# Optimization experiments

Hardware: AMD Instinct MI355X
Metric: run time of the kernel (lower is better)

The kernel has to match this reference:

```python
"""Hybrid bidirectional encoder layer (Hymba-style parallel head groups) applied to two request batches with shared weights.

Inputs : x_prompt (BATCH, SEQ, D_MODEL), x_sample (DEC_BATCH, DEC_SEQ, D_MODEL), plus all layer weights.
Outputs: (y_prompt (BATCH, SEQ, D_MODEL), y_sample (DEC_BATCH, DEC_SEQ, D_MODEL)).

Per layer: h = RMSNorm(x); one combined input projection whose columns are split into
  [S5 input u | MLA query latent | MLA kv latent | MLA shared rotary key];
  head group A: bidirectional S5 diagonal complex SSM (groups of 16 channels, 64-dim state each) + GLU;
  head group B: multi-head latent attention with decoupled rotary key, dense bidirectional;
  each group output RMS-normalised, concatenated, one output projection, residual add;
  then RMSNorm -> gated MLP with centred depthwise conv (width 3) -> residual add.
Final RMSNorm.
"""
import math
import jax
import jax.numpy as jnp
from jax import lax


D_MODEL = 4096
BATCH = 2
SEQ = 8192
DEPTH = 1
DEC_BATCH = 2
DEC_SEQ = 4096

MIX_WIDTH = D_MODEL
SSM_WIDTH = MIX_WIDTH // 2
SSM_GROUP = 16
SSM_GROUPS = SSM_WIDTH // SSM_GROUP
SSM_STATE = 64
ATTN_WIDTH = MIX_WIDTH - SSM_WIDTH
V_HEAD_DIM = 128
N_HEADS = ATTN_WIDTH // V_HEAD_DIM
QK_NOPE_DIM = 128
QK_ROPE_DIM = 64
Q_LORA_RANK = 896
KV_LORA_RANK = 512
IN_COLS = SSM_WIDTH + Q_LORA_RANK + KV_LORA_RANK + QK_ROPE_DIM
D_FF = 11008
CONV_WIDTH = 3
Q_BLOCK = 128
ROPE_THETA = 10000.0
EPS = 1e-6


def rms_norm(x, g):
    xf = x.astype(jnp.float32)
    xf = xf * lax.rsqrt(jnp.mean(xf * xf, axis=-1, keepdims=True) + EPS)
    return (xf * g.astype(jnp.float32)).astype(x.dtype)


def rope_tables(length):
    inv = 1.0 / (ROPE_THETA ** (jnp.arange(0, QK_ROPE_DIM, 2, dtype=jnp.float32) / QK_ROPE_DIM))
    ang = jnp.arange(length, dtype=jnp.float32)[:, None] * inv[None, :]
    return jnp.cos(ang)[:, None, :], jnp.sin(ang)[:, None, :]


def apply_rope(x, cos, sin):
    xf = x.astype(jnp.float32)
    half = QK_ROPE_DIM // 2
    x1, x2 = xf[..., :half], xf[..., half:]
    return jnp.concatenate([x1 * cos - x2 * sin, x2 * cos + x1 * sin], axis=-1).astype(x.dtype)


def _ssm_combine(earlier, later):
    a_i, b_i = earlier
    a_j, b_j = later
    return a_j * a_i, a_j * b_i + b_j


def s5_mixer(u, a_re, a_im, b_re, b_im, c_re, c_im, log_dt, d_skip, glu_w):
    bsz, length, _ = u.shape
    uf = u.astype(jnp.float32).reshape(bsz, length, SSM_GROUPS, SSM_GROUP)
    lam = lax.complex(a_re.astype(jnp.float32), a_im.astype(jnp.float32))
    dt = jnp.exp(log_dt.astype(jnp.float32))[..., None]
    abar = jnp.exp(lam * dt)
    bmat = lax.complex(b_re.astype(jnp.float32), b_im.astype(jnp.float32))
    bbar = ((abar - 1.0) / lam)[..., None] * bmat
    cmat = lax.complex(c_re.astype(jnp.float32), c_im.astype(jnp.float32))
    uc = uf.astype(jnp.complex64)
    y = d_skip.astype(jnp.float32) * uf
    for direction in range(2):
        bu = jnp.einsum('blgh,gph->blgp', uc, bbar[direction])
        a_el = jnp.broadcast_to(abar[direction], bu.shape)
        _, states = lax.associative_scan(_ssm_combine, (a_el, bu), reverse=(direction == 1), axis=1)
        y = y + jnp.real(jnp.einsum('blgp,ghp->blgh', states, cmat[direction]))
    y = y.reshape(bsz, length, SSM_WIDTH).astype(u.dtype)
    g = jax.nn.gelu(y)
    return g * jax.nn.sigmoid(g @ glu_w)


def mla_mixer(q_lat, kv_lat, k_rope_raw, q_norm_g, w_q_up, kv_norm_g, w_kv_up):
    bsz, length, _ = q_lat.shape
    q = (rms_norm(q_lat, q_norm_g) @ w_q_up).reshape(bsz, length, N_HEADS, QK_NOPE_DIM + QK_ROPE_DIM)
    kv = (rms_norm(kv_lat, kv_norm_g) @ w_kv_up).reshape(bsz, length, N_HEADS, QK_NOPE_DIM + V_HEAD_DIM)
    cos, sin = rope_tables(length)
    q_nope = q[..., :QK_NOPE_DIM]
    q_rope = apply_rope(q[..., QK_NOPE_DIM:], cos, sin)
    k_nope = kv[..., :QK_NOPE_DIM]
    v = kv[..., QK_NOPE_DIM:]
    k_rope = apply_rope(k_rope_raw[:, :, None, :], cos, sin)[:, :, 0, :]
    qb = min(Q_BLOCK, length)
    nb = length // qb
    qn_blocks = q_nope.reshape(bsz, nb, qb, N_HEADS, QK_NOPE_DIM).swapaxes(0, 1)
    qr_blocks = q_rope.reshape(bsz, nb, qb, N_HEADS, QK_ROPE_DIM).swapaxes(0, 1)
    scale = (QK_NOPE_DIM + QK_ROPE_DIM) ** -0.5

    def attend(blk):
        qn, qr = blk
        s = jnp.einsum('bqhd,bkhd->bhqk', qn, k_nope) + jnp.einsum('bqhr,bkr->bhqk', qr, k_rope)
        p = jax.nn.softmax(s.astype(jnp.float32) * scale, axis=-1).astype(v.dtype)
        return jnp.einsum('bhqk,bkhd->bqhd', p, v)

    out = lax.map(attend, (qn_blocks, qr_blocks))
    return out.swapaxes(0, 1).reshape(bsz, length, ATTN_WIDTH)


def conv_ffn(h, w_up, w_gate, conv_w, conv_b, w_down):
    up = h @ w_up
    pad = jnp.pad(up, ((0, 0), (1, 1), (0, 0)))
    up = pad[:, :-2] * conv_w[0] + pad[:, 1:-1] * conv_w[1] + pad[:, 2:] * conv_w[2] + conv_b
    return (jax.nn.silu(up) * (h @ w_gate)) @ w_down


def encode(x, w_in, norm_mix_g, ssm_a_re, ssm_a_im, ssm_b_re, ssm_b_im, ssm_c_re, ssm_c_im,
           ssm_log_dt, ssm_d, ssm_glu_w, q_norm_g, w_q_up, kv_norm_g, w_kv_up, ssm_out_norm_g,
           attn_out_norm_g, w_out, norm_ffn_g, w_ffn_up, w_ffn_gate, ffn_conv_w, ffn_conv_b,
           w_ffn_down, norm_final_g):
    o1 = SSM_WIDTH
    o2 = o1 + Q_LORA_RANK
    o3 = o2 + KV_LORA_RANK
    for l in range(DEPTH):
        h = rms_norm(x, norm_mix_g[l])
        proj = h @ w_in[l]
        ssm_out = s5_mixer(proj[..., :o1], ssm_a_re[l], ssm_a_im[l], ssm_b_re[l], ssm_b_im[l],
                           ssm_c_re[l], ssm_c_im[l], ssm_log_dt[l], ssm_d[l], ssm_glu_w[l])
        attn_out = mla_mixer(proj[..., o1:o2], proj[..., o2:o3], proj[..., o3:],
                             q_norm_g[l], w_q_up[l], kv_norm_g[l], w_kv_up[l])
        merged = jnp.concatenate([rms_norm(ssm_out, ssm_out_norm_g[l]),
                                  rms_norm(attn_out, attn_out_norm_g[l])], axis=-1)
        x = x + merged @ w_out[l]
        x = x + conv_ffn(rms_norm(x, norm_ffn_g[l]), w_ffn_up[l], w_ffn_gate[l],
                         ffn_conv_w[l], ffn_conv_b[l], w_ffn_down[l])
    return rms_norm(x, norm_final_g)


def setup_inputs(seed: int = 0) -> dict:
    key = jax.random.key(seed)
    ks = jax.random.split(key, 32)
    f32 = jnp.float32

    def nrm(k, shape, scale):
        return jax.random.normal(k, shape, f32) * scale

    def gain(k, shape):
        return 1.0 + 0.02 * jax.random.normal(k, shape, f32)

    a_re = -0.5 + 0.01 * jax.random.normal(ks[4], (DEPTH, 2, SSM_GROUPS, SSM_STATE), f32)
    a_im = math.pi * jnp.arange(SSM_STATE, dtype=f32) + 0.01 * jax.random.normal(ks[5], (DEPTH, 2, SSM_GROUPS, SSM_STATE), f32)
    log_dt = jax.random.uniform(ks[10], (DEPTH, 2, SSM_GROUPS), f32, math.log(0.001), math.log(0.1))
    return {
        'x_prompt': jax.random.normal(ks[0], (BATCH, SEQ, D_MODEL), f32),
        'x_sample': jax.random.normal(ks[1], (DEC_BATCH, DEC_SEQ, D_MODEL), f32),
        'w_in': nrm(ks[2], (DEPTH, D_MODEL, IN_COLS), D_MODEL ** -0.5),
        'norm_mix_g': gain(ks[3], (DEPTH, D_MODEL)),
        'ssm_a_re': a_re,
        'ssm_a_im': a_im,
        'ssm_b_re': nrm(ks[6], (DEPTH, 2, SSM_GROUPS, SSM_STATE, SSM_GROUP), (2 * SSM_GROUP) ** -0.5),
        'ssm_b_im': nrm(ks[7], (DEPTH, 2, SSM_GROUPS, SSM_STATE, SSM_GROUP), (2 * SSM_GROUP) ** -0.5),
        'ssm_c_re': nrm(ks[8], (DEPTH, 2, SSM_GROUPS, SSM_GROUP, SSM_STATE), (2 * SSM_STATE) ** -0.5),
        'ssm_c_im': nrm(ks[9], (DEPTH, 2, SSM_GROUPS, SSM_GROUP, SSM_STATE), (2 * SSM_STATE) ** -0.5),
        'ssm_log_dt': log_dt,
        'ssm_d': nrm(ks[11], (DEPTH, SSM_GROUPS, SSM_GROUP), 1.0),
        'ssm_glu_w': nrm(ks[12], (DEPTH, SSM_WIDTH, SSM_WIDTH), SSM_WIDTH ** -0.5),
        'q_norm_g': gain(ks[13], (DEPTH, Q_LORA_RANK)),
        'w_q_up': nrm(ks[14], (DEPTH, Q_LORA_RANK, N_HEADS * (QK_NOPE_DIM + QK_ROPE_DIM)), Q_LORA_RANK ** -0.5),
        'kv_norm_g': gain(ks[15], (DEPTH, KV_LORA_RANK)),
        'w_kv_up': nrm(ks[16], (DEPTH, KV_LORA_RANK, N_HEADS * (QK_NOPE_DIM + V_HEAD_DIM)), KV_LORA_RANK ** -0.5),
        'ssm_out_norm_g': gain(ks[17], (DEPTH, SSM_WIDTH)),
        'attn_out_norm_g': gain(ks[18], (DEPTH, ATTN_WIDTH)),
        'w_out': nrm(ks[19], (DEPTH, MIX_WIDTH, D_MODEL), MIX_WIDTH ** -0.5),
        'norm_ffn_g': gain(ks[20], (DEPTH, D_MODEL)),
        'w_ffn_up': nrm(ks[21], (DEPTH, D_MODEL, D_FF), D_MODEL ** -0.5),
        'w_ffn_gate': nrm(ks[22], (DEPTH, D_MODEL, D_FF), D_MODEL ** -0.5),
        'ffn_conv_w': nrm(ks[23], (DEPTH, CONV_WIDTH, D_FF), CONV_WIDTH ** -0.5),
        'ffn_conv_b': nrm(ks[24], (DEPTH, D_FF), 0.02),
        'w_ffn_down': nrm(ks[25], (DEPTH, D_FF, D_MODEL), D_FF ** -0.5),
        'norm_final_g': gain(ks[26], (D_MODEL,)),
    }


def reference(x_prompt, x_sample, w_in, norm_mix_g, ssm_a_re, ssm_a_im, ssm_b_re, ssm_b_im,
              ssm_c_re, ssm_c_im, ssm_log_dt, ssm_d, ssm_glu_w, q_norm_g, w_q_up, kv_norm_g,
              w_kv_up, ssm_out_norm_g, attn_out_norm_g, w_out, norm_ffn_g, w_ffn_up, w_ffn_gate,
              ffn_conv_w, ffn_conv_b, w_ffn_down, norm_final_g):
    y_prompt = encode(x_prompt, w_in, norm_mix_g, ssm_a_re, ssm_a_im, ssm_b_re, ssm_b_im, ssm_c_re,
                      ssm_c_im, ssm_log_dt, ssm_d, ssm_glu_w, q_norm_g, w_q_up, kv_norm_g, w_kv_up,
                      ssm_out_norm_g, attn_out_norm_g, w_out, norm_ffn_g, w_ffn_up, w_ffn_gate,
                      ffn_conv_w, ffn_conv_b, w_ffn_down, norm_final_g)
    y_sample = encode(x_sample, w_in, norm_mix_g, ssm_a_re, ssm_a_im, ssm_b_re, ssm_b_im, ssm_c_re,
                      ssm_c_im, ssm_log_dt, ssm_d, ssm_glu_w, q_norm_g, w_q_up, kv_norm_g, w_kv_up,
                      ssm_out_norm_g, attn_out_norm_g, w_out, norm_ffn_g, w_ffn_up, w_ffn_gate,
                      ffn_conv_w, ffn_conv_b, w_ffn_down, norm_final_g)
    return (y_prompt, y_sample)
```

## Files before the change

### kernel.hip

```cpp
#include <hip/hip_runtime.h>
#include <hip/hip_bf16.h>
#include <cstdio>
#include <cstdint>

namespace pg8 {
#define PG8_LAS __attribute__((address_space(3)))
typedef unsigned short bf16_t;
typedef short bf16x8 __attribute__((ext_vector_type(8)));
typedef float f32x4 __attribute__((ext_vector_type(4)));
typedef float f32x2 __attribute__((ext_vector_type(2)));
typedef unsigned u32x4 __attribute__((ext_vector_type(4)));
typedef unsigned u32x2 __attribute__((ext_vector_type(2)));
constexpr int BM = 256, BK = 64, HALF = 128, HTB = HALF * BK * 2  , STAGE_BYTES = 8 * HTB, NXCD = 8, WGM = 8;

__host__ __device__ __forceinline__ int lds_byte(int r, int c) { const int st = (r >> 4) * 2 + (c >> 5), rr = r & 15, cc = c & 31, ob = rr * 64 + cc * 2; return st * 1024 + (ob ^ (((ob >> 9) & 1) << 5)); }
__host__ __device__ __forceinline__ void stage_rc(int b, int& R, int& C) { const int st = b / 1024, sb = b % 1024, swz = sb ^ (((sb >> 9) & 1) << 5); R = (st >> 1) * 16 + swz / 64; C = (st & 1) * 32 + (swz % 64) / 2; }
__host__ __device__ __forceinline__ int perm32(int rho) { const int n = rho >> 4, i = rho & 15; return 8 * (i >> 2) + 4 * n + (i & 3); }

struct Unit { int pm, pn; };
struct Gemm { const bf16_t* A; const bf16_t* Bt; int lda, ldb, K; };

struct StaticOrder {
    int nM, nN, nwg, G, c;
    __host__ __device__ void init(int M, int N, int G_, int c_) { nM = M / BM; nN = N / BM; nwg = nM * nN; G = G_; c = c_; }
// ... 263 lines not shown
        EPI_ROWS; const int c0 = u.pn * 256 + wc * 32 + 8 * fq; const GAS float* rsp = (const GAS float*)(rstd_kv + c0); GAS bf16_t* op = (GAS bf16_t*)vt + (size_t)row0 * T + c0; LAUNDER(rsp); LAUNDER(op);
        GAS bf16_t* opp = op - 8 * fq + 16 * (fq & 1) + 4 * (fq >> 1);
#pragma unroll
        for (int bj = 0; bj < 2; ++bj) { const f32x4 r0 = *(const GAS f32x4*)(rsp + bj * 128), r1 = *(const GAS f32x4*)(rsp + bj * 128 + 4);
#pragma unroll
            for (int ai = 0; ai < 2; ++ai)
#pragma unroll
                for (int m = 0; m < 4; ++m) { const u32x4 w = pack8(acc[ai][bj][m][0] * r0, acc[ai][bj][m][1] * r1); GAS bf16_t* q_ = opp + (size_t)(ai * 128 + m * 16) * T + bj * 128;
                    *(GAS u32x2*)q_ = (u32x2){w.x, w.y}; *(GAS u32x2*)(q_ + 8) = (u32x2){w.z, w.w}; } }
    }
};
struct EpiGlu {
    static constexpr bool PERM = true, MIDK = false;
    const bf16_t* gact; bf16_t* merged; float* stA;
    __device__ __forceinline__ void midk(f32x4 (&)[2][2][4][2], const Unit&, int, int) const {}
    __device__ __forceinline__ void operator()(const f32x4 (&acc)[2][2][4][2], const Unit& u, int wr, int wc, int fr, int fq) const {
        EPI_ROWS; const int c0 = u.pn * 256 + wc * 32 + 8 * fq;
        const GAS bf16_t* gp = (const GAS bf16_t*)gact + (size_t)row0 * MIXW + c0; GAS bf16_t* op = (GAS bf16_t*)merged + (size_t)row0 * DM + c0; GAS float* sp = (GAS float*)stA + (size_t)row0 * 32 + u.pn * 4 + wc; LAUNDER(gp); LAUNDER(op); LAUNDER(sp);
#pragma unroll
        for (int ai = 0; ai < 2; ++ai)
#pragma unroll
            for (int m = 0; m < 4; ++m) { float ss = 0.f;
#pragma unroll
                for (int bj = 0; bj < 2; ++bj) {
                    const u32x4 gw = *(const GAS u32x4*)(gp + (size_t)(ai * 128 + m * 16) * MIXW + bj * 128);
                    f32x4 v0, v1; const f32x4 a0 = acc[ai][bj][m][0], a1 = acc[ai][bj][m][1];
                    v0[0] = bflo(gw.x) * sigmoidf_fast(a0[0]); v0[1] = bfhi(gw.x) * sigmoidf_fast(a0[1]); v0[2] = bflo(gw.y) * sigmoidf_fast(a0[2]); v0[3] = bfhi(gw.y) * sigmoidf_fast(a0[3]);
                    v1[0] = bflo(gw.z) * sigmoidf_fast(a1[0]); v1[1] = bfhi(gw.z) * sigmoidf_fast(a1[1]); v1[2] = bflo(gw.w) * sigmoidf_fast(a1[2]); v1[3] = bfhi(gw.w) * sigmoidf_fast(a1[3]);
                    ss += sq8(v0, v1);
                    *(GAS u32x4*)(op + (size_t)(ai * 128 + m * 16) * DM + bj * 128) = pack8(v0, v1); }
                ss = red_fq(ss); if (fq == 0) sp[(size_t)(ai * 128 + m * 16) * 32] = ss; }
    }
};
struct EpiWout {
    static constexpr bool PERM = true, MIDK = true;
    const float* xp; const float* xs; const float* r2; const float* ratio; bf16_t* x1b; float* stA;
    __device__ __forceinline__ void midk(f32x4 (&acc)[2][2][4][2], const Unit& u, int wr, int fr) const {
        EPI_ROWS; const GAS float* rp = (const GAS float*)(ratio + row0); LAUNDER(rp);
#pragma unroll
        for (int ai = 0; ai < 2; ++ai)
#pragma unroll
            for (int m = 0; m < 4; ++m) { const float rt = rp[ai * 128 + m * 16];
#pragma unroll
                for (int bj = 0; bj < 2; ++bj)
#pragma unroll
                    for (int n = 0; n < 2; ++n) acc[ai][bj][m][n] *= rt; }
    }
    __device__ __forceinline__ void operator()(const f32x4 (&acc)[2][2][4][2], const Unit& u, int wr, int wc, int fr, int fq) const {
        EPI_ROWS; const int c0 = u.pn * 256 + wc * 32 + 8 * fq; const int rowt = u.pm * 256;
        const GAS float* xin = (const GAS float*)(rowt < 16384 ? xp + (size_t)row0 * DM : xs + (size_t)(row0 - 16384) * DM) + c0;
        const GAS float* rsp = (const GAS float*)(r2 + row0); GAS bf16_t* bo = (GAS bf16_t*)x1b + (size_t)row0 * DM + c0; GAS float* sp = (GAS float*)stA + (size_t)row0 * 64 + u.pn * 4 + wc;
        LAUNDER(xin); LAUNDER(rsp); LAUNDER(bo); LAUNDER(sp);
#pragma unroll
        for (int ai = 0; ai < 2; ++ai)
#pragma unroll
            for (int m = 0; m < 4; ++m) { const float rs = rsp[ai * 128 + m * 16]; float ss = 0.f; const size_t ro = (size_t)(ai * 128 + m * 16) * DM;
#pragma unroll
                for (int bj = 0; bj < 2; ++bj) {
                    const f32x4 v0 = *(const GAS f32x4*)(xin + ro + bj * 128) + acc[ai][bj][m][0] * rs, v1 = *(const GAS f32x4*)(xin + ro + bj * 128 + 4) + acc[ai][bj][m][1] * rs;
                    ss += sq8(v0, v1);
                    *(GAS u32x4*)(bo + ro + bj * 128) = pack8(v0, v1); }
                ss = red_fq(ss); if (fq == 0) sp[(size_t)(ai * 128 + m * 16) * 64] = ss; }
    }
};
__device__ __forceinline__ float dpp_ror1(float v) { return __builtin_bit_cast(float, __builtin_amdgcn_update_dpp(0, __builtin_bit_cast(int, v), 0x121, 0xf, 0xf, false)); }
__device__ __forceinline__ float dpp_rol1(float v) { return __builtin_bit_cast(float, __builtin_amdgcn_update_dpp(0, __builtin_bit_cast(int, v), 0x12f, 0xf, 0xf, false)); }
struct EpiFfnA {
    static constexpr bool PERM = true, MIDK = false;
    const float* rstd; int row_base; bf16_t* act; bf16_t* halo_up; bf16_t* halo_gate; const float* cw; const float* cb;
    __device__ __forceinline__ void midk(f32x4 (&)[2][2][4][2], const Unit&, int, int) const {}
    __device__ __forceinline__ void operator()(const f32x4 (&acc)[2][2][4][2], const Unit& u, int wr, int wc, int fr, int fq) const {
        EPI_ROWS; const int f0 = u.pn * 128 + wc * 32 + 8 * fq;
        const GAS float* rsp = (const GAS float*)(rstd + row_base + row0); GAS bf16_t* actp = (GAS bf16_t*)act + (size_t)row0 * DFF + f0;
        const int strip0 = u.pm * 4 + wr;
        GAS bf16_t* hup_p = (GAS bf16_t*)halo_up + (size_t)strip0 * 4 * DFF + f0; GAS bf16_t* hg_p = (GAS bf16_t*)halo_gate + (size_t)strip0 * 2 * DFF + f0;
        const GAS float* cwp = (const GAS float*)(cw + f0); const GAS float* cbp = (const GAS float*)(cb + f0);
        asm volatile("" : "+v"(rsp), "+v"(actp), "+v"(hup_p), "+v"(hg_p), "+v"(cwp), "+v"(cbp));
#pragma unroll
        for (int ai = 0; ai < 2; ++ai) {
            float rs[4];
#pragma unroll
            for (int m = 0; m < 4; ++m) rs[m] = rsp[ai * 128 + m * 16];
            u32x2 keep[4];
#pragma unroll
            for (int n = 0; n < 2; ++n) {
                const f32x4 w0 = *(const GAS f32x4*)(cwp + 4 * n), w1 = *(const GAS f32x4*)(cwp + DFF + 4 * n), w2 = *(const GAS f32x4*)(cwp + 2 * DFF + 4 * n), wb = *(const GAS f32x4*)(cbp + 4 * n);
                f32x4 res[4], Uu[4];
#pragma unroll
                for (int e = 0; e < 4; ++e) {
                    float U[4], R[4], L[4];
#pragma unroll
                    for (int m = 0; m < 4; ++m) { U[m] = acc[ai][0][m][n][e] * rs[m]; R[m] = dpp_ror1(U[m]); L[m] = dpp_rol1(U[m]); Uu[m][e] = U[m]; }
#pragma unroll
                    for (int m = 0; m < 4; ++m) {
                        const float prev = (fr == 0) ? R[m > 0 ? m - 1 : 0] : R[m];
                        const float next = (fr == 15) ? L[m < 3 ? m + 1 : 3] : L[m];
                        const float cv = w0[e] * prev + w1[e] * U[m] + w2[e] * next + wb[e];
                        res[m][e] = cv * sigmoidf_fast(cv) * (acc[ai][1][m][n][e] * rs[m]);
                    }
                }
#pragma unroll
                for (int m = 0; m < 4; ++m) {
                    const bool edge = (m == 0 && fr == 0) || (m == 3 && fr == 15);
                    { u32x2 w; w.x = cvt_pk_bf16(res[m][0], res[m][1]); w.y = cvt_pk_bf16(res[m][2], res[m][3]);
                      if (n == 0) keep[m] = w; else if (!edge) *(GAS u32x4*)(actp + (size_t)(ai * 128 + m * 16) * DFF) = (u32x4){keep[m].x, keep[m].y, w.x, w.y}; }
                    if (m == 0 || m == 3) {
                        const int hs = (m == 0) ? (fr == 0 ? 0 : (fr == 1 ? 1 : -1)) : (fr == 14 ? 2 : (fr == 15 ? 3 : -1));
                        if (hs >= 0) { u32x2 w; w.x = cvt_pk_bf16(Uu[m][0], Uu[m][1]); w.y = cvt_pk_bf16(Uu[m][2], Uu[m][3]);
                            *(GAS u32x2*)(hup_p + ((size_t)(ai * 2) * 4 + hs) * DFF + 4 * n) = w;
                            if (hs == 0 || hs == 3) { const f32x4 gv = acc[ai][1][m][n] * rs[m]; u32x2 wg; wg.x = cvt_pk_bf16(gv[0], gv[1]); wg.y = cvt_pk_bf16(gv[2], gv[3]);
                                *(GAS u32x2*)(hg_p + ((size_t)(ai * 2) * 2 + (hs == 3 ? 1 : 0)) * DFF + 4 * n) = wg; } }
                    }
                }
            }
        }
    }
};
struct EpiDown {
    static constexpr bool PERM = true, MIDK = false;
// ... 282 lines not shown
        __builtin_amdgcn_s_waitcnt(0);
        unsigned nloc = b.st[0], nx = b.st[1];
        if (nloc == 0u) { xcd_barrier_complete(bar, b.x, nloc, nx); b.st[0] = nloc; b.st[1] = nx; }
        const unsigned old = xb_add(&bar[XB_XSUB(b.x)], 1u);
        const unsigned gen = old / nloc;
        if (old + 1u == (gen + 1u) * nloc) {
            __builtin_amdgcn_fence(__ATOMIC_RELEASE, "agent");
            asm volatile("s_waitcnt vmcnt(0)" ::: "memory");
            const unsigned og = xb_add(&bar[XB_TOP], 1u);
            const unsigned tg = og / nx;
            if (og + 1u == (tg + 1u) * nx) xb_add(&bar[XB_TOPGEN], 1u);
            else XB_SPIN(xb_ld(&bar[XB_TOPGEN]) == tg, bar);
            __builtin_amdgcn_fence(__ATOMIC_ACQUIRE, "agent");
            xb_add(&bar[XB_XGEN(b.x)], 1u);
            asm volatile("s_waitcnt vmcnt(0)" ::: "memory");
        } else {
            XB_SPIN(xb_ld(&bar[XB_XGEN(b.x)]) == gen, bar);
            __builtin_amdgcn_fence(__ATOMIC_ACQUIRE, "agent");
            asm volatile("s_waitcnt vmcnt(0)" ::: "memory");
        }
    }
    __syncthreads();
}

__device__ __forceinline__ float wave_sum(float v) {
#pragma unroll
    for (int o = 1; o < 64; o <<= 1) v += __shfl_xor(v, o);
    return v;
}
template <class RowMap>
__device__ __forceinline__ void transpose_item(const float* W, int K, int N, bf16* WT, const float* g1, const float* g2, int ksplit, RowMap rm, LAS float* scr, int item, int lane) {
    const int nblk = N / 64; int kb, nb;
    if ((nblk & 3) == 0) { const int w = item & 7, rest = item >> 3, q = nblk >> 2; nb = (rest % q) * 4 + (w & 3); kb = (rest / q) * 2 + (w >> 2); }
    else { kb = item / nblk; nb = item % nblk; }
    const int k0 = 64 * kb, n0 = 64 * nb;
    f32x2 wv[32];
    const GAS f32x2* wp = (const GAS f32x2*)((const GAS float*)W + (size_t)(k0 + (lane >> 5)) * N + n0) + (lane & 31);
#pragma unroll
    for (int i = 0; i < 32; ++i) wv[i] = *(const GAS f32x2*)((const GAS float*)wp + (size_t)(2 * i) * N);
    float gn[32];
#pragma unroll
    for (int i = 0; i < 32; ++i) { const int k = k0 + 2 * i + (lane >> 5); gn[i] = g1 ? (k < ksplit ? g1[k] : g2[k - ksplit]) : 1.0f; }
    const int c = lane & 7;
#pragma unroll
    for (int sub = 0; sub < 2; ++sub) {
#pragma unroll
        for (int i = 0; i < 32; ++i) { const int kk = 2 * i + (lane >> 5); scr[kk * 33 + (lane & 31)] = (sub ? wv[i].y : wv[i].x) * gn[i]; }
        LDS_WAIT(); asm volatile("" ::: "memory");
#pragma unroll
        for (int j = 0; j < 4; ++j) { const int nl = (lane >> 3) + 8 * j; const LAS float* s = scr + (8 * c) * 33 + nl;
            v4u o; o.x = pg8::cvt_pk_bf16(s[0 * 33], s[1 * 33]); o.y = pg8::cvt_pk_bf16(s[2 * 33], s[3 * 33]); o.z = pg8::cvt_pk_bf16(s[4 * 33], s[5 * 33]); o.w = pg8::cvt_pk_bf16(s[6 * 33], s[7 * 33]);
            *(GAS v4u*)(WT + (size_t)rm(n0 + 2 * nl + sub) * K + k0 + 8 * c) = o; }
        LDS_WAIT(); asm volatile("" ::: "memory");
    }
}
struct RmId  { __device__ __forceinline__ int operator()(int n) const { return n; } };
struct RmWin { __device__ __forceinline__ int operator()(int n) const { if (n < 2944) return n; if (n < 3456) return n + 128; const int i = n - 3456; return 3584 + (i < 32 ? 2 * i : 2 * (i - 32) + 1); } };
struct RmQ   { __device__ __forceinline__ int operator()(int n) const { const int r = n % 192, hb = n - r; if (r < 128) return n; const int i = r - 128; return hb + 128 + (i < 32 ? 2 * i : 2 * (i - 32) + 1); } };
struct RmKV  { __device__ __forceinline__ int operator()(int n) const { const int h = n >> 8, c = n & 255; return c < 128 ? h * 128 + c : 2048 + h * 128 + (c - 128); } };
struct RmUp  { __device__ __forceinline__ int operator()(int n) const { return (n >> 7) * 256 + (n & 127); } };
struct RmGate{ __device__ __forceinline__ int operator()(int n) const { return (n >> 7) * 256 + 128 + (n & 127); } };

__device__ __forceinline__ void sincos_d(double a, double& s, double& c) {
    const double kd = __builtin_rint(a * 0.63661977236758134308); const long k = (long)kd;
    double r = __builtin_fma(-kd, 1.57079632679489655800e+00, a); r = __builtin_fma(-kd, 6.12323399573676603587e-17, r);
    const double r2 = r * r;
    double sp = 1.0 / 6227020800.0; sp = sp * r2 - 1.0 / 39916800.0; sp = sp * r2 + 1.0 / 362880.0; sp = sp * r2 - 1.0 / 5040.0; sp = sp * r2 + 1.0 / 120.0; sp = sp * r2 - 1.0 / 6.0; sp = sp * r2 * r + r;
    double cp = 1.0 / 479001600.0; cp = cp * r2 - 1.0 / 3628800.0; cp = cp * r2 + 1.0 / 40320.0; cp = cp * r2 - 1.0 / 720.0; cp = cp * r2 + 1.0 / 24.0; cp = cp * r2 - 0.5; cp = cp * r2 + 1.0;
    const int q = (int)(k & 3);
    s = (q == 0) ? sp : (q == 1) ? cp : (q == 2) ? -sp : -cp;
    c = (q == 0) ? cp : (q == 1) ? -sp : (q == 2) ? -cp : sp;
}

__device__ __forceinline__ void ssm_weights_group(int g, const float* a_re, const float* a_im, const float* b_re, const float* b_im, const float* c_re, const float* c_im,
                                                  const float* log_dt, const float* dskip, bf16* W1t, bf16* W2t, LAS float* L, int tid) {
    LAS float* PW = L;
    LAS float* BB = PW + 2 * 17 * 64 * 2;
    LAS float* CC = BB + 2 * 64 * 16 * 2;
    LAS float* KT = CC + 2 * 16 * 64 * 2;
    for (int i = tid; i < 2 * 17 * 64; i += 512) { const int d = i / (17 * 64), e = (i / 64) % 17, p = i & 63;
        const double dt = exp((double)log_dt[d * 128 + g]); const double are = a_re[(d * 128 + g) * 64 + p], aim = a_im[(d * 128 + g) * 64 + p];
        const double mag = exp((double)e * dt * are); double s, c; sincos_d((double)e * dt * aim, s, c);
        PW[i * 2] = (float)(mag * c); PW[i * 2 + 1] = (float)(mag * s); }
    for (int i = tid; i < 2 * 64 * 16; i += 512) { const int d = i / 1024, p = (i >> 4) & 63, h = i & 15;
        const double dt = exp((double)log_dt[d * 128 + g]); const double are = a_re[(d * 128 + g) * 64 + p], aim = a_im[(d * 128 + g) * 64 + p];
        const double x = dt * are, y = dt * aim; double sy, cy, sh, ch; sincos_d(y, sy, cy); sincos_d(0.5 * y, sh, ch);
        const double em1 = expm1(x); const double re1 = em1 * cy - 2.0 * sh * sh, im1 = (em1 + 1.0) * sy;
        const double den = are * are + aim * aim; const double qre = (re1 * are + im1 * aim) / den, qim = (im1 * are - re1 * aim) / den;
        const size_t bi = ((size_t)((d * 128 + g) * 64 + p)) * 16 + h; const double br = b_re[bi], bim = b_im[bi];
        BB[i * 2] = (float)(qre * br - qim * bim); BB[i * 2 + 1] = (float)(qre * bim + qim * br); }
    for (int i = tid; i < 2 * 16 * 64; i += 512) { const int d = i / 1024, h = (i >> 6) & 15, p = i & 63; const size_t ci = ((size_t)((d * 128 + g) * 16 + h)) * 64 + p;
        CC[i * 2] = c_re[ci]; CC[i * 2 + 1] = c_im[ci]; }
    __syncthreads();
    { const int d = tid >> 8, e = (tid >> 4) & 15, h = tid & 15; float acc[16];
#pragma unroll
        for (int q = 0; q < 16; ++q) acc[q] = 0.f;
        for (int p = 0; p < 64; ++p) { const float cr = CC[((d * 16 + h) * 64 + p) * 2], ci = CC[((d * 16 + h) * 64 + p) * 2 + 1];
            const float pr = PW[((d * 17 + e) * 64 + p) * 2], pi = PW[((d * 17 + e) * 64 + p) * 2 + 1];
            const float tr = cr * pr - ci * pi, ti = cr * pi + ci * pr; const LAS f32x4* bp = (const LAS f32x4*)(BB + ((d * 64 + p) * 16) * 2);
#pragma unroll
            for (int q = 0; q < 8; ++q) { const f32x4 b = bp[q]; acc[2 * q] += tr * b[0] - ti * b[1]; acc[2 * q + 1] += tr * b[2] - ti * b[3]; } }
#pragma unroll
        for (int q = 0; q < 16; ++q) KT[((d * 16 + e) * 16 + h) * 16 + q] = acc[q]; }
    __syncthreads();
    for (int i = tid; i < 256 * 32; i += 512) { const int n = i >> 5, k0 = (i & 31) * 8; const int d = n >> 7, im = (n >> 6) & 1, p = n & 63; const int s = k0 >> 4, h0 = k0 & 15, e = d ? s : 15 - s;
        const float pr = PW[((d * 17 + e) * 64 + p) * 2], pi = PW[((d * 17 + e) * 64 + p) * 2 + 1]; float v[8];
// ... 46 lines not shown
#define PHB unsigned char* wsl = args.ws; unsigned char* outl = (unsigned char*)args.out; asm volatile("" : "+s"(wsl), "+s"(outl)); \
    int tid = wave0 * 64 + (int)__builtin_amdgcn_mbcnt_hi(~0u, __builtin_amdgcn_mbcnt_lo(~0u, 0u)); asm volatile("" : "+v"(tid)); const int lane = tid & 63, wave = wave0; \
    const int gw = vcu * NWAVES + wave, gt = vcu * (NWAVES * 64) + tid; (void)lane; (void)gw; (void)gt; (void)wsl; (void)outl
#define x_p (args.in[0])
#define x_s (args.in[1])
#define rstd_x ((float*)(wsl + WS_RSTDX))
#define rstd_q ((float*)(wsl + WS_RSTDQ))
#define rstd_kv ((float*)(wsl + WS_RSTDKV))
#define r2v ((float*)(wsl + WS_R2))
#define ratio ((float*)(wsl + WS_RATIO))
#define rstd_x1 ((float*)(wsl + WS_RSTDX1))
#define stA ((float*)(wsl + WS_STA))
#define stB ((float*)(wsl + WS_STB))
#define stQ ((float*)(wsl + WS_STQ))
#define stKV ((float*)(wsl + WS_STKV))
#define ropetab ((float*)(wsl + WS_ROPE))
#define Wi ((bf16*)(wsl + WS_WIN))
#define Wglu ((bf16*)(wsl + WS_WGLU))
#define Wq ((bf16*)(wsl + WS_WQ))
#define Wkv ((bf16*)(wsl + WS_WKV))
#define Wout ((bf16*)(wsl + WS_WOUT))
#define Wug ((bf16*)(wsl + WS_WUG))
#define Wdn ((bf16*)(wsl + WS_WDN))
#define W1t ((bf16*)(wsl + WS_W1T))
#define W2t ((bf16*)(wsl + WS_W2T))
#define bufA ((bf16*)(wsl + WS_A))
#define bufB ((bf16*)(wsl + WS_B))
#define qlat ((bf16*)(wsl + WS_QLAT))
#define kvlat ((bf16*)(wsl + WS_KVLAT))
#define krope ((bf16*)(wsl + WS_KROPE))
#define gact ((bf16*)(wsl + WS_GACT))
#define hup ((bf16*)(wsl + WS_HUP))
#define hgate ((bf16*)(wsl + WS_HGATE))
#define X ((bf16*)(outl + OUT_X))
#define kvb ((bf16*)(outl + OUT_KV))
#define vtb ((bf16*)(outl + OUT_KV) + (size_t)T * 2048)
#define xoutf ((float*)outl)
    for (int u = threadIdx.x; u < (LDS_BYTES - LDSCTL_OFF) / 4; u += NWAVES * 64) ((LAS unsigned*)(ldsb + LDSCTL_OFF))[u] = 0u;
    __syncthreads();
    XcdBarrier bar = xcd_barrier_post((unsigned*)(ctl + CW_BAR), MISC + 8);
    const int lo = args.ph_lo, hi = args.ph_hi;
#ifndef PHMASK
#define PHMASK 0xfffffffu
#endif
#define IN(k) (((PHMASK >> ((k) < 9 ? (k) : ((k) >= 18 ? 12 : 9 + ((k) - 9) % 3))) & 1u) && lo <= (k) && (k) < hi)
#define SEAM(k) do { if (IN(k) && IN((k) + 1)) xcd_barrier(bar); } while (0)

#pragma unroll 1
    for (int rep = 0; rep < PROBE_P0; ++rep)
    if (IN(0)) {
        PHB;
        if (rep) __syncthreads();
        if (vcu < 128) ssm_weights_group(vcu, args.in[4], args.in[5], args.in[6], args.in[7], args.in[8], args.in[9], args.in[10], args.in[11], W1t, W2t, (LAS float*)ldsb, tid);
        LAS float* scr = (LAS float*)(ldsb + wave * 16384);
        constexpr int I_IN = 64 * 55, I_GLU = 32 * 32, I_Q = 14 * 48, I_KV = 8 * 64, I_OUT = 64 * 64, I_UP = 64 * 172, I_DN = 172 * 64;
        constexpr int NITEMS = I_IN + I_GLU + I_Q + I_KV + I_OUT + 2 * I_UP + I_DN;
#ifndef PROBE_TR
#define PROBE_TR 1
#endif
#ifndef PROBE_X
#define PROBE_X 1
#endif
        for (int it2 = gw; it2 < PROBE_TR * NITEMS; it2 += NGW) { const int it = it2 % NITEMS;
            int r = it;
            if (r < I_IN) { transpose_item(args.in[2], 4096, 3520, Wi, args.in[3], args.in[3], 4096, RmWin(), scr, r, lane); continue; } r -= I_IN;
            if (r < I_GLU) { transpose_item(args.in[12], 2048, 2048, Wglu, nullptr, nullptr, 0, RmId(), scr, r, lane); continue; } r -= I_GLU;
            if (r < I_Q) { transpose_item(args.in[14], 896, 3072, Wq, args.in[13], args.in[13], 896, RmQ(), scr, r, lane); continue; } r -= I_Q;
            if (r < I_KV) { transpose_item(args.in[16], 512, 4096, Wkv, args.in[15], args.in[15], 512, RmKV(), scr, r, lane); continue; } r -= I_KV;
            if (r < I_OUT) { transpose_item(args.in[19], 4096, 4096, Wout, args.in[17], args.in[18], 2048, RmId(), scr, r, lane); continue; } r -= I_OUT;
            if (r < I_UP) { transpose_item(args.in[21], 4096, 11008, Wug, args.in[20], args.in[20], 4096, RmUp(), scr, r, lane); continue; } r -= I_UP;
            if (r < I_UP) { transpose_item(args.in[22], 4096, 11008, Wug, args.in[20], args.in[20], 4096, RmGate(), scr, r, lane); continue; } r -= I_UP;
            transpose_item(args.in[25], 11008, 4096, Wdn, nullptr, nullptr, 0, RmId(), scr, r, lane);
        }
        for (int i = gt; i < 320 * 512; i += NGT) { const int rr = i >> 9, c8 = (i & 511) * 8; const int row = rr < 128 ? 2944 + rr : 3648 + (rr - 128);
            *(GAS v4u*)(Wi + (size_t)row * 4096 + c8) = (v4u){0u, 0u, 0u, 0u}; }
        for (int m2 = gw; m2 < PROBE_X * T; m2 += NGW) { const int m = m2 % T; const float* xr = m < 16384 ? x_p + (size_t)m * DM : x_s + (size_t)(m - 16384) * DM;
            f32x4 v[16]; float s = 0.f;
#pragma unroll
            for (int j = 0; j < 16; ++j) { v[j] = *((const GAS f32x4*)xr + lane + 64 * j); s += (v[j].x * v[j].x + v[j].y * v[j].y) + (v[j].z * v[j].z + v[j].w * v[j].w); }
            s = wave_sum(s); if (lane == 0) rstd_x[m] = 1.0f / sqrtf(s * (1.0f / DM) + EPS);
            GAS v2u* o8 = (GAS v2u*)(bufA + (size_t)m * DM) + lane;
#pragma unroll
            for (int j = 0; j < 16; ++j) o8[64 * j] = (v2u){pg8::cvt_pk_bf16(v[j].x, v[j].y), pg8::cvt_pk_bf16(v[j].z, v[j].w)}; }
        for (int i = gt; i < 8192 * 32; i += NGT) { const int pos = i >> 5, k = i & 31; const double inv = exp(-(double)k * (9.210340371976184 / 32.0));
            double s, c; sincos_d((double)pos * inv, s, c); *(GAS f32x2*)(ropetab + (size_t)i * 2) = (f32x2){(float)c, (float)s}; }
    }
    SEAM(0);

#pragma unroll 1
    for (int rep = 0; rep < PROBE_P1; ++rep)
    if (IN(1)) {
        PHB;
        pg8::Gemm g{bufA, Wi, DM, DM, DM}; pg8::StaticOrder S; S.init(T, 3840, G, bx);
        pg8::EpiWin E{rstd_x, X, qlat, kvlat, krope, stQ, stKV, ropetab};
        pg8::gemm_phase(ldsb, g, S, E, tid);
    }
    SEAM(1);

    if (IN(2)) {
        PHB;
        pg8::Gemm g{X + 256, W1t, 512, 256, 256}; pg8::GroupOrder S{768, 6, G, bx};
        pg8::EpiSsm1 E{X};
        pg8::gemm_phase(ldsb, g, S, E, tid);
        for (int r = gt; r < T; r += NGT) { float s = 0.f;
#pragma unroll
            for (int j = 0; j < 4; ++j) { const f32x4 v = *(const GAS f32x4*)(stQ + (size_t)r * 16 + 4 * j); s += (v.x + v.y) + (v.z + v.w); }
            rstd_q[r] = 1.0f / sqrtf(s * (1.0f / QLAT) + EPS); float s2 = 0.f;
#pragma unroll
            for (int j = 0; j < 2; ++j) { const f32x4 v = *(const GAS f32x4*)(stKV + (size_t)r * 8 + 4 * j); s2 += (v.x + v.y) + (v.z + v.w); }
            rstd_kv[r] = 1.0f / sqrtf(s2 * (1.0f / KVLAT) + EPS); }
    }
    SEAM(2);

    if (IN(3)) {
        PHB;
        const bool scan_cu = (G == 256) ? ((vcu & 1) == 0) : true;
        if (G == 256 ? scan_cu : (wave < 4)) { const int task = (G == 256) ? (vcu >> 1) * 8 + wave : vcu * 4 + wave;
            if (task < 1024) { const int seq = task >> 8, g = (task >> 1) & 127, dir = task & 1, p = lane;
                const int c0 = seq < 2 ? seq * 512 : 1024 + (seq - 2) * 256, nc = seq < 2 ? 512 : 256;
                const double dt = exp((double)args.in[10][dir * 128 + g]); const double are = args.in[4][(dir * 128 + g) * 64 + p], aim = args.in[5][(dir * 128 + g) * 64 + p];
                const double mag = exp(16.0 * dt * are); double sn, cs; sincos_d(16.0 * dt * aim, sn, cs);
                const float ar = (float)(mag * cs), ai = (float)(mag * sn);
                GAS bf16* Xg = (GAS bf16*)X + (size_t)g * NCHUNK * 512 + dir * 128 + p;
                float zr = 0.f, zi = 0.f;
                for (int cb = 0; cb < nc; cb += 16) {
                    unsigned short sre[16], sim[16];
#pragma unroll
                    for (int i = 0; i < 16; ++i) { const int c = dir ? (c0 + nc - 1 - (cb + i)) : (c0 + cb + i); sre[i] = Xg[(size_t)c * 512]; sim[i] = Xg[(size_t)c * 512 + 64]; }
#pragma unroll
                    for (int i = 0; i < 16; ++i) { const int c = dir ? (c0 + nc - 1 - (cb + i)) : (c0 + cb + i);
                        Xg[(size_t)c * 512] = (bf16)f2bf(zr); Xg[(size_t)c * 512 + 64] = (bf16)f2bf(zi);
                        const float sr = bf2f(sre[i]), si = bf2f(sim[i]); const float nr = ar * zr - ai * zi + sr, ni = ar * zi + ai * zr + si; zr = nr; zi = ni; }
                }
            }
        }
        __syncthreads();
// ... 160 lines not shown
```

Baseline: 9.457 ms.

## Software-pipeline weight transposes, batch residual loads, and double-row RMS prep

The weight-transpose prep loop becomes per-matrix ranges that load the next tile into registers while the current one is written out through LDS, using a new 64x64 tile shape with 4-wide loads and a tile-order swizzle. The input RMS/bf16 conversion loop now handles two rows per iteration so their loads overlap. The residual epilogue prefetches all residual values before doing the arithmetic, with schedule barriers around it. The DPP helpers switch to mov_dpp. The aim is to hide global-load latency in memory-bound prep phases, at the cost of higher register pressure.

```diff
diff --git a/kernel.hip b/kernel.hip
--- a/kernel.hip
+++ b/kernel.hip
@@ -339,19 +339,27 @@
         const GAS float* rsp = (const GAS float*)(r2 + row0); GAS bf16_t* bo = (GAS bf16_t*)x1b + (size_t)row0 * DM + c0; GAS float* sp = (GAS float*)stA + (size_t)row0 * 64 + u.pn * 4 + wc;
         LAUNDER(xin); LAUNDER(rsp); LAUNDER(bo); LAUNDER(sp);
 #pragma unroll
-        for (int ai = 0; ai < 2; ++ai)
-#pragma unroll
-            for (int m = 0; m < 4; ++m) { const float rs = rsp[ai * 128 + m * 16]; float ss = 0.f; const size_t ro = (size_t)(ai * 128 + m * 16) * DM;
+        for (int ai = 0; ai < 2; ++ai) {
+            f32x4 xv[4][2][2]; float rs[4];
+#pragma unroll
+            for (int m = 0; m < 4; ++m) { const size_t ro = (size_t)(ai * 128 + m * 16) * DM; rs[m] = rsp[ai * 128 + m * 16];
+#pragma unroll
+                for (int bj = 0; bj < 2; ++bj) { xv[m][bj][0] = *(const GAS f32x4*)(xin + ro + bj * 128); xv[m][bj][1] = *(const GAS f32x4*)(xin + ro + bj * 128 + 4); } }
+            __builtin_amdgcn_sched_barrier(0);
+#pragma unroll
+            for (int m = 0; m < 4; ++m) { float ss = 0.f; const size_t ro = (size_t)(ai * 128 + m * 16) * DM;
 #pragma unroll
                 for (int bj = 0; bj < 2; ++bj) {
-                    const f32x4 v0 = *(const GAS f32x4*)(xin + ro + bj * 128) + acc[ai][bj][m][0] * rs, v1 = *(const GAS f32x4*)(xin + ro + bj * 128 + 4) + acc[ai][bj][m][1] * rs;
+                    const f32x4 v0 = xv[m][bj][0] + acc[ai][bj][m][0] * rs[m], v1 = xv[m][bj][1] + acc[ai][bj][m][1] * rs[m];
                     ss += sq8(v0, v1);
                     *(GAS u32x4*)(bo + ro + bj * 128) = pack8(v0, v1); }
                 ss = red_fq(ss); if (fq == 0) sp[(size_t)(ai * 128 + m * 16) * 64] = ss; }
+            __builtin_amdgcn_sched_barrier(0);
+        }
     }
 };
-__device__ __forceinline__ float dpp_ror1(float v) { return __builtin_bit_cast(float, __builtin_amdgcn_update_dpp(0, __builtin_bit_cast(int, v), 0x121, 0xf, 0xf, false)); }
-__device__ __forceinline__ float dpp_rol1(float v) { return __builtin_bit_cast(float, __builtin_amdgcn_update_dpp(0, __builtin_bit_cast(int, v), 0x12f, 0xf, 0xf, false)); }
+__device__ __forceinline__ float dpp_ror1(float v) { return __builtin_bit_cast(float, __builtin_amdgcn_mov_dpp(__builtin_bit_cast(int, v), 0x121, 0xf, 0xf, false)); }
+__device__ __forceinline__ float dpp_rol1(float v) { return __builtin_bit_cast(float, __builtin_amdgcn_mov_dpp(__builtin_bit_cast(int, v), 0x12f, 0xf, 0xf, false)); }
 struct EpiFfnA {
     static constexpr bool PERM = true, MIDK = false;
     const float* rstd; int row_base; bf16_t* act; bf16_t* halo_up; bf16_t* halo_gate; const float* cw; const float* cb;
@@ -740,6 +748,56 @@
             v4u o; o.x = pg8::cvt_pk_bf16(s[0 * 33], s[1 * 33]); o.y = pg8::cvt_pk_bf16(s[2 * 33], s[3 * 33]); o.z = pg8::cvt_pk_bf16(s[4 * 33], s[5 * 33]); o.w = pg8::cvt_pk_bf16(s[6 * 33], s[7 * 33]);
             *(GAS v4u*)(WT + (size_t)rm(n0 + 2 * nl + sub) * K + k0 + 8 * c) = o; }
         LDS_WAIT(); asm volatile("" ::: "memory");
+    }
+}
+__device__ __forceinline__ void tr_coords(int N, int item, int& k0, int& n0) { const int nblk = N / 64; int kb, nb;
+    if ((nblk & 3) == 0) { const int w = item & 7, rest = item >> 3, q = nblk >> 2; nb = (rest % q) * 4 + (w & 3); kb = (rest / q) * 2 + (w >> 2); } else { kb = item / nblk; nb = item % nblk; }
+    k0 = 64 * kb; n0 = 64 * nb; }
+__device__ __forceinline__ void tr_load(const float* W, int N, const float* g1, const float* g2, int ksplit, int item, int lane, f32x4 (&wv)[16], f32x4 (&gq)[4]) {
+    int k0, n0; tr_coords(N, item, k0, n0);
+    const int kb = k0 + 16 * (lane >> 4);
+    const GAS float* wp = (const GAS float*)W + (size_t)kb * N + n0 + 4 * (lane & 15);
+#pragma unroll
+    for (int i = 0; i < 16; ++i) wv[i] = *(const GAS f32x4*)(wp + (size_t)i * N);
+    if (g1) { const GAS float* gp = (const GAS float*)(kb < ksplit ? g1 + kb : g2 + (kb - ksplit));
+#pragma unroll
+        for (int j = 0; j < 4; ++j) gq[j] = *(const GAS f32x4*)(gp + 4 * j); }
+    else {
+#pragma unroll
+        for (int j = 0; j < 4; ++j) gq[j] = (f32x4){1.f, 1.f, 1.f, 1.f}; }
+}
+constexpr int TRS = 66;
+template <class RowMap>
+__device__ __forceinline__ void tr_emit(int K, int N, bf16* WT, RowMap rm, LAS float* scr, int item, int lane, const f32x4 (&wv)[16], const f32x4 (&gq)[4]) {
+    int k0, n0; tr_coords(N, item, k0, n0);
+    LAS float* wr_ = scr + (16 * (lane >> 4)) * TRS + 4 * (lane & 15);
+#pragma unroll
+    for (int i = 0; i < 16; ++i) { const float gg = gq[i >> 2][i & 3]; const f32x4 v = wv[i] * gg;
+        *(LAS f32x2*)(wr_ + i * TRS) = (f32x2){v[0], v[1]}; *(LAS f32x2*)(wr_ + i * TRS + 2) = (f32x2){v[2], v[3]}; }
+    LDS_WAIT(); asm volatile("" ::: "memory");
+    const int c = lane & 7;
+#pragma unroll
+    for (int j = 0; j < 8; ++j) { const int nl = (lane >> 3) + 8 * j; const LAS float* s = scr + (8 * c) * TRS + nl;
+        v4u o; o.x = pg8::cvt_pk_bf16(s[0 * TRS], s[1 * TRS]); o.y = pg8::cvt_pk_bf16(s[2 * TRS], s[3 * TRS]); o.z = pg8::cvt_pk_bf16(s[4 * TRS], s[5 * TRS]); o.w = pg8::cvt_pk_bf16(s[6 * TRS], s[7 * TRS]);
+        *(GAS v4u*)(WT + (size_t)rm(n0 + nl) * K + k0 + 8 * c) = o; }
+    LDS_WAIT(); asm volatile("" ::: "memory");
+}
+template <class RowMap>
+__device__ __forceinline__ void transpose_range(const float* W, int K, int N, bf16* WT, const float* g1, const float* g2, int ksplit, RowMap rm, LAS float* scr, int first, int last, int stride, int lane) {
+    if (first >= last) return;
+    f32x4 wa[16], wb[16], ga[4], gb[4];
+    int it = first; tr_load(W, N, g1, g2, ksplit, it, lane, wa, ga);
+#pragma unroll 1
+    for (;;) {
+        const int n1 = it + stride; const bool h1 = n1 < last;
+        if (h1) tr_load(W, N, g1, g2, ksplit, n1, lane, wb, gb);
+        tr_emit(K, N, WT, rm, scr, it, lane, wa, ga);
+        if (!h1) break;
+        const int n2 = n1 + stride; const bool h2 = n2 < last;
+        if (h2) tr_load(W, N, g1, g2, ksplit, n2, lane, wa, ga);
+        tr_emit(K, N, WT, rm, scr, n1, lane, wb, gb);
+        if (!h2) break;
+        it = n2;
     }
 }
 struct RmId  { __device__ __forceinline__ int operator()(int n) const { return n; } };
@@ -892,36 +950,41 @@
         PHB;
         if (rep) __syncthreads();
         if (vcu < 128) ssm_weights_group(vcu, args.in[4], args.in[5], args.in[6], args.in[7], args.in[8], args.in[9], args.in[10], args.in[11], W1t, W2t, (LAS float*)ldsb, tid);
-        LAS float* scr = (LAS float*)(ldsb + wave * 16384);
+        LAS float* scr = (LAS float*)(ldsb + wave * (64 * TRS * 4));
         constexpr int I_IN = 64 * 55, I_GLU = 32 * 32, I_Q = 14 * 48, I_KV = 8 * 64, I_OUT = 64 * 64, I_UP = 64 * 172, I_DN = 172 * 64;
-        constexpr int NITEMS = I_IN + I_GLU + I_Q + I_KV + I_OUT + 2 * I_UP + I_DN;
-#ifndef PROBE_TR
-#define PROBE_TR 1
-#endif
-#ifndef PROBE_X
-#define PROBE_X 1
-#endif
-        for (int it2 = gw; it2 < PROBE_TR * NITEMS; it2 += NGW) { const int it = it2 % NITEMS;
-            int r = it;
-            if (r < I_IN) { transpose_item(args.in[2], 4096, 3520, Wi, args.in[3], args.in[3], 4096, RmWin(), scr, r, lane); continue; } r -= I_IN;
-            if (r < I_GLU) { transpose_item(args.in[12], 2048, 2048, Wglu, nullptr, nullptr, 0, RmId(), scr, r, lane); continue; } r -= I_GLU;
-            if (r < I_Q) { transpose_item(args.in[14], 896, 3072, Wq, args.in[13], args.in[13], 896, RmQ(), scr, r, lane); continue; } r -= I_Q;
-            if (r < I_KV) { transpose_item(args.in[16], 512, 4096, Wkv, args.in[15], args.in[15], 512, RmKV(), scr, r, lane); continue; } r -= I_KV;
-            if (r < I_OUT) { transpose_item(args.in[19], 4096, 4096, Wout, args.in[17], args.in[18], 2048, RmId(), scr, r, lane); continue; } r -= I_OUT;
-            if (r < I_UP) { transpose_item(args.in[21], 4096, 11008, Wug, args.in[20], args.in[20], 4096, RmUp(), scr, r, lane); continue; } r -= I_UP;
-            if (r < I_UP) { transpose_item(args.in[22], 4096, 11008, Wug, args.in[20], args.in[20], 4096, RmGate(), scr, r, lane); continue; } r -= I_UP;
-            transpose_item(args.in[25], 11008, 4096, Wdn, nullptr, nullptr, 0, RmId(), scr, r, lane);
-        }
+#define TR_M(off, W_, K_, N_, WT_, G1, G2, KS, RM, CNT) transpose_range(W_, K_, N_, WT_, G1, G2, KS, RM, scr, ((gw - (off)) % NGW + NGW) % NGW, CNT, NGW, lane)
+        TR_M(0, args.in[2], 4096, 3520, Wi, args.in[3], args.in[3], 4096, RmWin(), I_IN);
+        TR_M(I_IN, args.in[12], 2048, 2048, Wglu, nullptr, nullptr, 0, RmId(), I_GLU);
+        TR_M(I_IN + I_GLU, args.in[14], 896, 3072, Wq, args.in[13], args.in[13], 896, RmQ(), I_Q);
+        TR_M(I_IN + I_GLU + I_Q, args.in[16], 512, 4096, Wkv, args.in[15], args.in[15], 512, RmKV(), I_KV);
+        TR_M(I_IN + I_GLU + I_Q + I_KV, args.in[19], 4096, 4096, Wout, args.in[17], args.in[18], 2048, RmId(), I_OUT);
+        TR_M(I_IN + I_GLU + I_Q + I_KV + I_OUT, args.in[21], 4096, 11008, Wug, args.in[20], args.in[20], 4096, RmUp(), I_UP);
+        TR_M(I_IN + I_GLU + I_Q + I_KV + I_OUT + I_UP, args.in[22], 4096, 11008, Wug, args.in[20], args.in[20], 4096, RmGate(), I_UP);
+        TR_M(I_IN + I_GLU + I_Q + I_KV + I_OUT + 2 * I_UP, args.in[25], 11008, 4096, Wdn, nullptr, nullptr, 0, RmId(), I_DN);
+#undef TR_M
         for (int i = gt; i < 320 * 512; i += NGT) { const int rr = i >> 9, c8 = (i & 511) * 8; const int row = rr < 128 ? 2944 + rr : 3648 + (rr - 128);
             *(GAS v4u*)(Wi + (size_t)row * 4096 + c8) = (v4u){0u, 0u, 0u, 0u}; }
-        for (int m2 = gw; m2 < PROBE_X * T; m2 += NGW) { const int m = m2 % T; const float* xr = m < 16384 ? x_p + (size_t)m * DM : x_s + (size_t)(m - 16384) * DM;
-            f32x4 v[16]; float s = 0.f;
-#pragma unroll
-            for (int j = 0; j < 16; ++j) { v[j] = *((const GAS f32x4*)xr + lane + 64 * j); s += (v[j].x * v[j].x + v[j].y * v[j].y) + (v[j].z * v[j].z + v[j].w * v[j].w); }
+        for (int m = gw; m < T; m += 2 * NGW) {
+            const int m1 = m + NGW; const bool h1 = m1 < T;
+            const float* xr0 = m < 16384 ? x_p + (size_t)m * DM : x_s + (size_t)(m - 16384) * DM; const float* xr1 = !h1 ? xr0 : (m1 < 16384 ? x_p + (size_t)m1 * DM : x_s + (size_t)(m1 - 16384) * DM);
+            f32x4 v[16], w[16]; float s = 0.f, s1 = 0.f;
+#pragma unroll
+            for (int j = 0; j < 16; ++j) v[j] = *((const GAS f32x4*)xr0 + lane + 64 * j);
+#pragma unroll
+            for (int j = 0; j < 16; ++j) w[j] = *((const GAS f32x4*)xr1 + lane + 64 * j);
+#pragma unroll
+            for (int j = 0; j < 16; ++j) s += (v[j].x * v[j].x + v[j].y * v[j].y) + (v[j].z * v[j].z + v[j].w * v[j].w);
             s = wave_sum(s); if (lane == 0) rstd_x[m] = 1.0f / sqrtf(s * (1.0f / DM) + EPS);
-            GAS v2u* o8 = (GAS v2u*)(bufA + (size_t)m * DM) + lane;
-#pragma unroll
-            for (int j = 0; j < 16; ++j) o8[64 * j] = (v2u){pg8::cvt_pk_bf16(v[j].x, v[j].y), pg8::cvt_pk_bf16(v[j].z, v[j].w)}; }
+            { GAS v2u* o8 = (GAS v2u*)(bufA + (size_t)m * DM) + lane;
+#pragma unroll
+              for (int j = 0; j < 16; ++j) o8[64 * j] = (v2u){pg8::cvt_pk_bf16(v[j].x, v[j].y), pg8::cvt_pk_bf16(v[j].z, v[j].w)}; }
+            if (h1) {
+#pragma unroll
+                for (int j = 0; j < 16; ++j) s1 += (w[j].x * w[j].x + w[j].y * w[j].y) + (w[j].z * w[j].z + w[j].w * w[j].w);
+                s1 = wave_sum(s1); if (lane == 0) rstd_x[m1] = 1.0f / sqrtf(s1 * (1.0f / DM) + EPS);
+                GAS v2u* o8 = (GAS v2u*)(bufA + (size_t)m1 * DM) + lane;
+#pragma unroll
+                for (int j = 0; j < 16; ++j) o8[64 * j] = (v2u){pg8::cvt_pk_bf16(w[j].x, w[j].y), pg8::cvt_pk_bf16(w[j].z, w[j].w)}; } }
         for (int i = gt; i < 8192 * 32; i += NGT) { const int pos = i >> 5, k = i & 31; const double inv = exp(-(double)k * (9.210340371976184 / 32.0));
             double s, c; sincos_d((double)pos * inv, s, c); *(GAS f32x2*)(ropetab + (size_t)i * 2) = (f32x2){(float)c, (float)s}; }
     }
```

Result: no change. 9.526 ms (+0.7%).
